# Optimization experiments

Hardware: AMD Instinct MI355X
Metric: run time of the kernel (lower is better)

## Reference

```python
"""Hybrid bidirectional encoder layer: parallel multi-scale pooling mixer and 2-D neighbourhood attention, merged by sigmoid gates, followed by a squared-ReLU MLP.

Inputs:
  x_prompt (BATCH, SEQ, D_MODEL)
  x_sample (DEC_BATCH, DEC_SEQ, D_MODEL)
  per-layer weights stacked along a leading DEPTH axis.
Outputs: (y_prompt (BATCH, SEQ, D_MODEL), y_sample (DEC_BATCH, DEC_SEQ, D_MODEL)).
"""
import jax, jax.numpy as jnp
from jax import lax
import numpy as np

D_MODEL = 1024
BATCH = 8
SEQ = 8192
DEPTH = 1
DEC_BATCH = 8
DEC_SEQ = 2048

GRID_W = 64
POOL_WIDTH = D_MODEL // 2
POOL_GROUPS = 4
POOL_GROUP_W = POOL_WIDTH // POOL_GROUPS
POOL_WINDOWS = (2, 4, 8, 16)
NA_HEADS = 8
NA_HEAD_DIM = 64
NA_WIDTH = NA_HEADS * NA_HEAD_DIM
NA_ROWS_MAX = 8
NA_COLS = 16
NA_KEY_COLS = 2 * NA_COLS
N_COL_BLOCKS = GRID_W // NA_COLS
D_FF = 4 * D_MODEL
N_BRANCH = 2
IN_WIDTH = POOL_WIDTH + 3 * NA_WIDTH + N_BRANCH * D_MODEL
RMS_EPS = 1e-6
NEG_INF = -1e30


def _rmsnorm(x, g):
    xf = x.astype(jnp.float32)
    var = jnp.mean(xf * xf, axis=-1, keepdims=True)
    return (xf * lax.rsqrt(var + RMS_EPS) * g.astype(jnp.float32)).astype(x.dtype)


def _multiscale_pool(p, w_grp, scale):
    """p: (B,S,POOL_WIDTH). Group g: centred mean over POOL_WINDOWS[g] positions minus the token,
    then per-group linear map and per-channel scale."""
    b, s, _ = p.shape
    pf = p.astype(jnp.float32)
    csum = jnp.concatenate([jnp.zeros((b, 1, POOL_WIDTH), jnp.float32), jnp.cumsum(pf, axis=1)], axis=1)
    t = np.arange(s)
    outs = []
    for g, w in enumerate(POOL_WINDOWS):
        lo = np.clip(t - w // 2, 0, s)
        hi = np.clip(t + w // 2, 0, s)
        cnt = jnp.asarray(hi - lo, jnp.float32)[None, :, None]
        sl = slice(g * POOL_GROUP_W, (g + 1) * POOL_GROUP_W)
        cg = csum[..., sl]
        mean = (jnp.take(cg, jnp.asarray(hi), axis=1) - jnp.take(cg, jnp.asarray(lo), axis=1)) / cnt
        outs.append(mean - pf[..., sl])
    pooled = jnp.stack(outs, axis=2).astype(p.dtype)
    mixed = jnp.einsum('bsgc,gcd->bsgd', pooled, w_grp).reshape(b, s, POOL_WIDTH)
    return mixed * scale


def _na_tables(rows):
    """Static index tables for the clamped min(8,ROWS) x 16 neighbourhood."""
    kr = min(NA_ROWS_MAX, rows)
    r = np.arange(rows)
    rs = np.clip(r - kr // 2, 0, rows - kr)
    row_idx = rs[:, None] + np.arange(kr)[None, :]
    dr = row_idx - r[:, None]
    c0 = np.arange(N_COL_BLOCKS) * NA_COLS
    kcs = np.clip(c0 - NA_COLS // 2, 0, GRID_W - NA_KEY_COLS)
    col_idx = kcs[:, None] + np.arange(NA_KEY_COLS)[None, :]
    qcol = c0[:, None] + np.arange(NA_COLS)[None, :]
    cs = np.clip(qcol - NA_COLS // 2, 0, GRID_W - NA_COLS)
    kc = col_idx[:, None, :]
    dc = kc - qcol[:, :, None]
    col_valid = (kc >= cs[..., None]) & (kc < cs[..., None] + NA_COLS)
    return kr, row_idx, dr, col_idx, dc, col_valid


def _neighbourhood_attention(q, k, v, rpb):
    """q,k,v: (B,S,NA_WIDTH) on a (ROWS, GRID_W) grid; rpb: (H, 2*NA_ROWS_MAX-1, 2*NA_COLS-1)."""
    b, s, _ = q.shape
    rows = s // GRID_W
    kr, row_idx, dr, col_idx, dc, col_valid = _na_tables(rows)
    dr_i = jnp.asarray(dr + NA_ROWS_MAX - 1)[:, None, None, :, None]
    dc_i = jnp.asarray(np.clip(dc + NA_COLS - 1, 0, 2 * NA_COLS - 2))[None, :, :, None, :]
    bias = rpb.astype(jnp.float32)[:, dr_i, dc_i]
    bias = jnp.where(jnp.asarray(col_valid)[None, None, :, :, None, :], bias, NEG_INF)
    row_idx_j = jnp.asarray(row_idx)
    col_idx_j = jnp.asarray(col_idx)
    scale = NA_HEAD_DIM ** -0.5
    grid = (b, rows, GRID_W, NA_HEADS, NA_HEAD_DIM)

    def one(args):
        qe, ke, ve = args
        qb = qe.reshape(rows, N_COL_BLOCKS, NA_COLS, NA_HEADS, NA_HEAD_DIM)
        kb = ke[row_idx_j][:, :, col_idx_j]
        vb = ve[row_idx_j][:, :, col_idx_j]
        sc = jnp.einsum('rnqhd,rinjhd->hrnqij', qb, kb,
                        preferred_element_type=jnp.float32) * scale + bias
        sh = sc.shape
        pr = jax.nn.softmax(sc.reshape(sh[:4] + (kr * NA_KEY_COLS,)), axis=-1).reshape(sh)
        o = jnp.einsum('hrnqij,rinjhd->rnqhd', pr.astype(ve.dtype), vb)
        return o.reshape(s, NA_WIDTH)

    return lax.map(one, (q.reshape(grid), k.reshape(grid), v.reshape(grid)))


def _layer(x, norm_mix, w_in, b_gate, w_pool_grp, pool_scale, w_pool_proj, rpb,
           w_na_proj, w_out, norm_mlp, w_ff1, w_ff2):
    xn = _rmsnorm(x, norm_mix)
    z = xn @ w_in
    o1 = POOL_WIDTH
    o2 = o1 + NA_WIDTH
    o3 = o2 + NA_WIDTH
    o4 = o3 + NA_WIDTH
    p, q, k, v, g = z[..., :o1], z[..., o1:o2], z[..., o2:o3], z[..., o3:o4], z[..., o4:]
    gates = jax.nn.sigmoid(g + b_gate)
    g_pool, g_na = gates[..., :D_MODEL], gates[..., D_MODEL:]
    pool_out = _multiscale_pool(p, w_pool_grp, pool_scale) @ w_pool_proj
    na_out = _neighbourhood_attention(q, k, v, rpb) @ w_na_proj
    x = x + (g_pool * pool_out + g_na * na_out) @ w_out
    xn = _rmsnorm(x, norm_mlp)
    hid = jnp.square(jax.nn.relu(xn @ w_ff1))
    return x + hid @ w_ff2


def _trunk(x, norm_mix, w_in, b_gate, w_pool_grp, pool_scale, w_pool_proj, rpb,
           w_na_proj, w_out, norm_mlp, w_ff1, w_ff2, norm_final):
    for l in range(DEPTH):
        x = _layer(x, norm_mix[l], w_in[l], b_gate[l], w_pool_grp[l], pool_scale[l],
                   w_pool_proj[l], rpb[l], w_na_proj[l], w_out[l], norm_mlp[l],
                   w_ff1[l], w_ff2[l])
    return _rmsnorm(x, norm_final)


def setup_inputs(seed: int = 0) -> dict:
    key = jax.random.key(seed)
    ks = jax.random.split(key, 16)
    f32 = jnp.float32
    nrm = lambda k, shape, s: jax.random.normal(k, shape, f32) * s
    return {
        "x_prompt": nrm(ks[0], (BATCH, SEQ, D_MODEL), 1.0),
        "x_sample": nrm(ks[1], (DEC_BATCH, DEC_SEQ, D_MODEL), 1.0),
        "norm_mix": 1.0 + nrm(ks[2], (DEPTH, D_MODEL), 0.02),
        "w_in": nrm(ks[3], (DEPTH, D_MODEL, IN_WIDTH), D_MODEL ** -0.5),
        "b_gate": nrm(ks[4], (DEPTH, N_BRANCH * D_MODEL), 0.1),
        "w_pool_grp": nrm(ks[5], (DEPTH, POOL_GROUPS, POOL_GROUP_W, POOL_GROUP_W), POOL_GROUP_W ** -0.5),
        "pool_scale": 1.0 + nrm(ks[6], (DEPTH, POOL_WIDTH), 0.02),
        "w_pool_proj": nrm(ks[7], (DEPTH, POOL_WIDTH, D_MODEL), POOL_WIDTH ** -0.5),
        "rpb": nrm(ks[8], (DEPTH, NA_HEADS, 2 * NA_ROWS_MAX - 1, 2 * NA_COLS - 1), 0.1),
        "w_na_proj": nrm(ks[9], (DEPTH, NA_WIDTH, D_MODEL), NA_WIDTH ** -0.5),
        "w_out": nrm(ks[10], (DEPTH, D_MODEL, D_MODEL), D_MODEL ** -0.5),
        "norm_mlp": 1.0 + nrm(ks[11], (DEPTH, D_MODEL), 0.02),
        "w_ff1": nrm(ks[12], (DEPTH, D_MODEL, D_FF), D_MODEL ** -0.5),
        "w_ff2": nrm(ks[13], (DEPTH, D_FF, D_MODEL), D_FF ** -0.5),
        "norm_final": 1.0 + nrm(ks[14], (D_MODEL,), 0.02),
    }


def reference(x_prompt, x_sample, norm_mix, w_in, b_gate, w_pool_grp, pool_scale, w_pool_proj,
              rpb, w_na_proj, w_out, norm_mlp, w_ff1, w_ff2, norm_final):
    y_prompt = _trunk(x_prompt, norm_mix, w_in, b_gate, w_pool_grp, pool_scale, w_pool_proj, rpb,
                      w_na_proj, w_out, norm_mlp, w_ff1, w_ff2, norm_final)
    y_sample = _trunk(x_sample, norm_mix, w_in, b_gate, w_pool_grp, pool_scale, w_pool_proj, rpb,
                      w_na_proj, w_out, norm_mlp, w_ff1, w_ff2, norm_final)
    return (y_prompt, y_sample)
```

## Files before the change

kernel.hip:

```cpp
#include <hip/hip_runtime.h>
#include <hip/hip_cooperative_groups.h>
#include <cstdio>
#include <cstdint>
namespace cg = cooperative_groups;
namespace pg8 {
#define PG8_LAS __attribute__((address_space(3)))
typedef unsigned short bf16_t;
typedef short bf16x8 __attribute__((ext_vector_type(8)));
typedef float f32x4 __attribute__((ext_vector_type(4)));
typedef unsigned u32x4 __attribute__((ext_vector_type(4)));
constexpr int BM = 256, BK = 64, HALF = 128, HTB = HALF * BK * 2  , STAGE_BYTES = 8 * HTB, NXCD = 8, WGM = 8;

__host__ __device__ __forceinline__ int lds_byte(int r, int c) { const int st = (r >> 4) * 2 + (c >> 5), rr = r & 15, cc = c & 31, ob = rr * 64 + cc * 2; return st * 1024 + (ob ^ (((ob >> 9) & 1) << 5)); }
__host__ __device__ __forceinline__ void stage_rc(int b, int& R, int& C) { const int st = b / 1024, sb = b % 1024, swz = sb ^ (((sb >> 9) & 1) << 5); R = (st >> 1) * 16 + swz / 64; C = (st & 1) * 32 + (swz % 64) / 2; }
__host__ __device__ __forceinline__ int perm32(int rho) { const int n = rho >> 4, i = rho & 15; return 8 * (i >> 2) + 4 * n + (i & 3); }

struct Unit { int pm, pn; };
struct Gemm { const bf16_t* A; const bf16_t* Bt; int M, N, K; };

struct StaticOrder {
    int nM, nN, nwg, G, c;
    __host__ __device__ void init(int M, int N, int G_, int c_) { nM = M / BM; nN = N / BM; nwg = nM * nN; G = G_; c = c_; }
    __host__ __device__ bool next(int i, Unit& u) const {
        const long L = (long)i * G + c; if (L >= nwg) return false;
        int wgid = (int)L; { const int q = nwg / NXCD, r = nwg % NXCD, xcd = wgid % NXCD, off = wgid / NXCD; wgid = (xcd < r ? xcd * (q + 1) : r * (q + 1) + (xcd - r) * q) + off; }
        const int nig = WGM * nN, gid = wgid / nig, fm = gid * WGM, gsz = (nM - fm) < WGM ? (nM - fm) : WGM;
        u.pm = fm + ((wgid % nig) % gsz); u.pn = (wgid % nig) / gsz; return true;
    }
    __device__ __forceinline__ void a_ready(const Unit&) const {}
    __device__ __forceinline__ void done(const Unit&) const {}
};

__device__ __forceinline__ unsigned cvt_pk_bf16(float lo, float hi) { unsigned r; asm volatile("v_cvt_pk_bf16_f32 %0, %1, %2" : "=v"(r) : "v"(lo), "v"(hi)); return r; }
typedef float f32x2 __attribute__((ext_vector_type(2)));
__device__ __forceinline__ float bf_lo(unsigned w) { return __uint_as_float(w << 16); }
__device__ __forceinline__ float bf_hi(unsigned w) { return __uint_as_float(w & 0xffff0000u); }
__device__ __forceinline__ float sigmoidf_fast(float x) { return __builtin_amdgcn_rcpf(1.0f + __builtin_amdgcn_exp2f(-1.4426950408889634f * x)); }
__device__ __forceinline__ u32x4 pack8(const f32x4 v0, const f32x4 v1) { u32x4 w; w.x = cvt_pk_bf16(v0[0], v0[1]); w.y = cvt_pk_bf16(v0[2], v0[3]); w.z = cvt_pk_bf16(v1[0], v1[1]); w.w = cvt_pk_bf16(v1[2], v1[3]); return w; }
__device__ __forceinline__ void unpack8(const u32x4 w, f32x4& v0, f32x4& v1) { v0 = (f32x4){bf_lo(w.x), bf_hi(w.x), bf_lo(w.y), bf_hi(w.y)}; v1 = (f32x4){bf_lo(w.z), bf_hi(w.z), bf_lo(w.w), bf_hi(w.w)}; }

struct EpiZ {
    static constexpr bool PERM = true, AFTER_DRAIN = false;
    bf16_t* PB; bf16_t* QKV; bf16_t* GT; const float* bgate;
    __device__ __forceinline__ void operator()(const f32x4 (&acc)[2][2][4][2], const Unit& u, int wr, int wc, int fr, int fq) const {
        constexpr size_t MTOK = 81920;
        const int row0 = u.pm * BM + wr * 64 + fr; const bool gate = u.pn >= 8;
        f32x4 bv[2][2];
        const int gcol0 = (u.pn & 7) * BM + wc * 32 + 8 * fq;
#pragma unroll
        for (int bj = 0; bj < 2; ++bj)
#pragma unroll
            for (int n = 0; n < 2; ++n) bv[bj][n] = gate ? *(const f32x4*)(bgate + gcol0 + bj * HALF + 4 * n) : (f32x4){0.f, 0.f, 0.f, 0.f};
        bf16_t* base; size_t rstride, bjstep;
        if (gate) { base = GT + gcol0; rstride = 2048; bjstep = HALF; }
        else if (u.pn < 2) { base = PB + u.pn * BM + wc * 32 + 8 * fq; rstride = 512; bjstep = HALF; }
        else { const int which = (u.pn - 2) >> 1, cw = ((u.pn - 2) & 1) * BM + wc * 32 + 8 * fq;
            base = QKV + (size_t)which * MTOK * 512 + (size_t)(cw >> 6) * MTOK * 64 + (cw & 63); rstride = 64; bjstep = 2 * MTOK * 64; }
#pragma unroll
        for (int ai = 0; ai < 2; ++ai)
#pragma unroll
            for (int m = 0; m < 4; ++m) { bf16_t* rowp = base + (size_t)(row0 + ai * HALF + m * 16) * rstride;
#pragma unroll
                for (int bj = 0; bj < 2; ++bj) { f32x4 v0 = acc[ai][bj][m][0], v1 = acc[ai][bj][m][1];
                    if (gate) { v0 += bv[bj][0]; v1 += bv[bj][1];
#pragma unroll
                        for (int e = 0; e < 4; ++e) { v0[e] = sigmoidf_fast(v0[e]); v1[e] = sigmoidf_fast(v1[e]); } }
                    *(u32x4*)(rowp + bj * bjstep) = pack8(v0, v1); } }
    }
};
template <bool ADD> struct EpiMix {
    static constexpr bool PERM = true, AFTER_DRAIN = false;
    bf16_t* MIX; const bf16_t* GT; int gcol0;
    __device__ __forceinline__ void operator()(const f32x4 (&acc)[2][2][4][2], const Unit& u, int wr, int wc, int fr, int fq) const {
        const int row0 = u.pm * BM + wr * 64 + fr; const int col0 = u.pn * BM + wc * 32 + 8 * fq;
#pragma unroll
        for (int ai = 0; ai < 2; ++ai)
#pragma unroll
            for (int m = 0; m < 4; ++m) { const size_t row = (size_t)(row0 + ai * HALF + m * 16);
#pragma unroll
                for (int bj = 0; bj < 2; ++bj) {
                    const u32x4 gw = *(const u32x4*)(GT + row * 2048 + gcol0 + col0 + bj * HALF);
                    f32x4 g0, g1; unpack8(gw, g0, g1);
                    f32x4 v0 = acc[ai][bj][m][0] * g0, v1 = acc[ai][bj][m][1] * g1;
                    bf16_t* op = MIX + row * 1024 + col0 + bj * HALF;
                    if (ADD) { const u32x4 ow = *(const u32x4*)op; f32x4 o0, o1; unpack8(ow, o0, o1); v0 += o0; v1 += o1; }
                    *(u32x4*)op = pack8(v0, v1); } }
    }
};
template <bool FINAL> struct EpiRes {
    static constexpr bool PERM = true, AFTER_DRAIN = false;
    const float* xa; const float* xb; int msplit;
    float* X1; bf16_t* X1G; const float* gmlp; float* SS;
    __device__ __forceinline__ void operator()(const f32x4 (&acc)[2][2][4][2], const Unit& u, int wr, int wc, int fr, int fq) const {
        const int row0 = u.pm * BM + wr * 64 + fr; const int col0 = u.pn * BM + wc * 32 + 8 * fq;
        const float* xs = (u.pm * BM < msplit) ? xa : xb - (size_t)msplit * 1024;
        f32x4 gv[2][2];
        if (!FINAL) {
#pragma unroll
            for (int bj = 0; bj < 2; ++bj)
#pragma unroll
                for (int n = 0; n < 2; ++n) gv[bj][n] = *(const f32x4*)(gmlp + col0 + bj * HALF + 4 * n);
        }
#pragma unroll
        for (int ai = 0; ai < 2; ++ai)
#pragma unroll
            for (int m = 0; m < 4; ++m) { const size_t row = (size_t)(row0 + ai * HALF + m * 16); float ss = 0.f;
#pragma unroll
                for (int bj = 0; bj < 2; ++bj) { const size_t off = row * 1024 + col0 + bj * HALF;
                    const f32x4 x0 = *(const f32x4*)(xs + off), x1 = *(const f32x4*)(xs + off + 4);
                    const f32x4 v0 = acc[ai][bj][m][0] + x0, v1 = acc[ai][bj][m][1] + x1;
                    *(f32x4*)(X1 + off) = v0; *(f32x4*)(X1 + off + 4) = v1;
                    ss += (v0[0] * v0[0] + v0[1] * v0[1]) + (v0[2] * v0[2] + v0[3] * v0[3]) + (v1[0] * v1[0] + v1[1] * v1[1]) + (v1[2] * v1[2] + v1[3] * v1[3]);
                    if (!FINAL) *(u32x4*)(X1G + off) = pack8(v0 * gv[bj][0], v1 * gv[bj][1]); }
                ss += __shfl_xor(ss, 16); ss += __shfl_xor(ss, 32);
                if (fq == 0) atomicAdd(SS + row, ss); }
    }
};
struct EpiHid {
    static constexpr bool PERM = true, AFTER_DRAIN = false;
    bf16_t* HID; const float* SS; float eps;
    __device__ __forceinline__ void operator()(const f32x4 (&acc)[2][2][4][2], const Unit& u, int wr, int wc, int fr, int fq) const {
        const int row0 = u.pm * BM + wr * 64 + fr; const int col0 = u.pn * BM + wc * 32 + 8 * fq;
#pragma unroll
        for (int ai = 0; ai < 2; ++ai)
#pragma unroll
            for (int m = 0; m < 4; ++m) { const size_t row = (size_t)(row0 + ai * HALF + m * 16);
                const float rs = __builtin_amdgcn_rsqf(SS[row] * (1.0f / 1024.0f) + eps);
#pragma unroll
                for (int bj = 0; bj < 2; ++bj) { f32x4 v0 = acc[ai][bj][m][0] * rs, v1 = acc[ai][bj][m][1] * rs;
#pragma unroll
                    for (int e = 0; e < 4; ++e) { const float a = fmaxf(v0[e], 0.f), b = fmaxf(v1[e], 0.f); v0[e] = a * a; v1[e] = b * b; }
                    *(u32x4*)(HID + row * 4096 + col0 + bj * HALF) = pack8(v0, v1); } }
    }
};

template <class Epi, class Sched, bool ALIGN_EPI = false, bool SP2 = false>
__device__ __forceinline__ void gemm_phase(PG8_LAS unsigned char* lds, const Gemm g, const Sched& S, const Epi& E) {
    const int tid = threadIdx.x, wid = __builtin_amdgcn_readfirstlane(tid >> 6), lane = tid & 63, wr = wid >> 2, wc = wid & 3, fr = lane & 15, fq = lane >> 4;
    const int K = g.K, nt = K / BK;
    unsigned voffA[2], voffB[2];
#pragma unroll
    for (int i = 0; i < 2; ++i) { int R, C; stage_rc(tid * 16 + i * 8192, R, C); const int Rb = Epi::PERM ? ((R & ~31) + perm32(R & 31)) : R;
        voffA[i] = (unsigned)(R * K + C) * 2u; voffB[i] = (unsigned)(Rb * K + C) * 2u; }
    const size_t kstep = (size_t)(BK * 2);
    const size_t hstep = (size_t)HALF * K * 2;
    const size_t tstep = 2 * hstep;
    const unsigned ldsw = (unsigned)wid * 1024u;
    const int aoff = lds_byte(wr * 64 + fr, fq * 8), boff = lds_byte(wc * 32 + fr, fq * 8);
#define PG8_SA(b, h) (((b) * 2 + (h)) * HTB)
#define PG8_SB(b, h) ((4 + (b) * 2 + (h)) * HTB)
#define PG8_STAGE(bufoff, gbase, voff) do { _Pragma("unroll") for (int _i = 0; _i < 2; ++_i) \
        __builtin_amdgcn_global_load_lds((const unsigned*)((const char*)(gbase) + (voff)[_i]), (PG8_LAS unsigned*)(lds + (bufoff) + ldsw + _i * 8192), 16, 0, 0); } while (0)
#define PG8_LDA(dst, b, h) do { _Pragma("unroll") for (int m = 0; m < 4; ++m) _Pragma("unroll") for (int k = 0; k < 2; ++k) dst[m][k] = *(const PG8_LAS bf16x8*)(lds + PG8_SA(b, h) + aoff + m * 2048 + k * 1024); } while (0)
#define PG8_LDB(dst, b, h) do { _Pragma("unroll") for (int n = 0; n < 2; ++n) _Pragma("unroll") for (int k = 0; k < 2; ++k) dst[n][k] = *(const PG8_LAS bf16x8*)(lds + PG8_SB(b, h) + boff + n * 2048 + k * 1024); } while (0)
#define PG8_MMA(ai, bj, At, Bt) do { __builtin_amdgcn_s_setprio(1); _Pragma("unroll") for (int m = 0; m < 4; ++m) _Pragma("unroll") for (int n = 0; n < 2; ++n) _Pragma("unroll") for (int k = 0; k < 2; ++k) \
        acc[ai][bj][m][n] = __builtin_amdgcn_mfma_f32_16x16x32_bf16(Bt[n][k], At[m][k], acc[ai][bj][m][n], 0, 0, 0); __builtin_amdgcn_s_setprio(0); } while (0)
#define PG8_WAIT_V(n) asm volatile("s_waitcnt vmcnt(" #n ")" ::: "memory")
#define PG8_WAIT_L(n) asm volatile("s_waitcnt lgkmcnt(" #n ")" ::: "memory")
#define PG8_BAR __builtin_amdgcn_s_barrier()
#define PG8_SCHED __builtin_amdgcn_sched_barrier(0)
    Unit cur, nxt; int ui = 0;
    if (!S.next(0, cur)) return;
    f32x4 acc[2][2][4][2];
#pragma unroll
    for (int a = 0; a < 2; ++a)
#pragma unroll
        for (int b = 0; b < 2; ++b)
#pragma unroll
            for (int m = 0; m < 4; ++m)
#pragma unroll
                for (int n = 0; n < 2; ++n) acc[a][b][m][n] = (f32x4){0.f, 0.f, 0.f, 0.f};
    bf16x8 At[4][2], B0[2][2], B1[2][2];
    const char* cA = (const char*)g.A + (size_t)cur.pm * tstep; const char* cB = (const char*)g.Bt + (size_t)cur.pn * tstep;
    S.a_ready(cur);
    if constexpr (SP2) {
        PG8_STAGE(PG8_SB(0, 0), cB, voffB); PG8_STAGE(PG8_SB(0, 1), cB + hstep, voffB); PG8_STAGE(PG8_SA(0, 0), cA, voffA); PG8_STAGE(PG8_SA(0, 1), cA + hstep, voffA);
        if (wr == 1) PG8_BAR;
        PG8_WAIT_V(2); PG8_BAR;
        PG8_STAGE(PG8_SB(1, 0), cB + kstep, voffB); PG8_STAGE(PG8_SA(1, 0), cA + kstep, voffA); PG8_STAGE(PG8_SB(1, 1), cB + hstep + kstep, voffB);
        PG8_WAIT_V(6); PG8_BAR;
    } else {
        PG8_STAGE(PG8_SB(0, 0), cB, voffB); PG8_STAGE(PG8_SA(0, 0), cA, voffA); PG8_STAGE(PG8_SB(0, 1), cB + hstep, voffB); PG8_STAGE(PG8_SA(0, 1), cA + hstep, voffA);
        if (wr == 1) PG8_BAR;
        PG8_WAIT_V(4); PG8_BAR;
        PG8_STAGE(PG8_SB(1, 0), cB + kstep, voffB); PG8_STAGE(PG8_SA(1, 0), cA + kstep, voffA); PG8_STAGE(PG8_SB(1, 1), cB + hstep + kstep, voffB);
        PG8_WAIT_V(6); PG8_BAR;
    }
    for (;;) {
        const bool has_next = S.next(ui + 1, nxt);
        const char* nA = has_next ? (const char*)g.A + (size_t)nxt.pm * tstep : cA; const char* nB = has_next ? (const char*)g.Bt + (size_t)nxt.pn * tstep : cB;
        for (int t = 0; t < nt; t += 2) {
            const bool last = (t == nt - 2);
            const char* a1 = cA + (size_t)(t + 1) * kstep;
            const char* a2 = last ? nA : cA + (size_t)(t + 2) * kstep; const char* b2 = last ? nB : cB + (size_t)(t + 2) * kstep;
            const char* a3 = a2 + kstep; const char* b3 = b2 + kstep;
            if (last && has_next) S.a_ready(nxt);
            if constexpr (SP2) {
            PG8_LDB(B0, 0, 0); PG8_LDB(B1, 0, 1); PG8_SCHED; PG8_LDA(At, 0, 0); PG8_STAGE(PG8_SA(1, 1), a1 + hstep, voffA);
            PG8_WAIT_V(8); PG8_WAIT_L(0); PG8_BAR; PG8_MMA(0, 0, At, B0); PG8_MMA(0, 1, At, B1); PG8_BAR; PG8_SCHED;
            PG8_LDA(At, 0, 1); PG8_STAGE(PG8_SB(0, 0), b2, voffB); PG8_STAGE(PG8_SB(0, 1), b2 + hstep, voffB); PG8_STAGE(PG8_SA(0, 0), a2, voffA);
            PG8_WAIT_V(8); PG8_WAIT_L(0); PG8_BAR; PG8_MMA(1, 0, At, B0); PG8_MMA(1, 1, At, B1); PG8_BAR; PG8_SCHED;
            PG8_LDB(B0, 1, 0); PG8_LDB(B1, 1, 1); PG8_SCHED; PG8_LDA(At, 1, 0); PG8_STAGE(PG8_SA(0, 1), a2 + hstep, voffA);
            PG8_WAIT_V(8); PG8_WAIT_L(0); PG8_BAR; PG8_MMA(0, 0, At, B0); PG8_MMA(0, 1, At, B1); PG8_BAR; PG8_SCHED;
            PG8_LDA(At, 1, 1); PG8_STAGE(PG8_SB(1, 0), b3, voffB); PG8_STAGE(PG8_SB(1, 1), b3 + hstep, voffB); PG8_STAGE(PG8_SA(1, 0), a3, voffA);
            PG8_WAIT_V(8); PG8_WAIT_L(0); PG8_BAR; PG8_MMA(1, 0, At, B0); PG8_MMA(1, 1, At, B1); PG8_BAR; PG8_SCHED;
            } else {
            PG8_LDB(B0, 0, 0); PG8_SCHED; PG8_LDA(At, 0, 0); PG8_STAGE(PG8_SA(1, 1), a1 + hstep, voffA);
            PG8_WAIT_L(8); PG8_BAR; PG8_WAIT_L(0); PG8_MMA(0, 0, At, B0); PG8_BAR; PG8_SCHED;
            PG8_LDB(B1, 0, 1); PG8_STAGE(PG8_SB(0, 0), b2, voffB);
            PG8_BAR; PG8_WAIT_L(0); PG8_MMA(0, 1, At, B1); PG8_BAR;
            PG8_LDA(At, 0, 1); PG8_STAGE(PG8_SA(0, 0), a2, voffA);
            PG8_BAR; PG8_WAIT_L(0); PG8_MMA(1, 0, At, B0); PG8_BAR; PG8_SCHED;
            PG8_STAGE(PG8_SB(0, 1), b2 + hstep, voffB);
            PG8_WAIT_V(6); PG8_BAR; PG8_MMA(1, 1, At, B1); PG8_BAR;
            PG8_LDB(B0, 1, 0); PG8_SCHED; PG8_LDA(At, 1, 0); PG8_STAGE(PG8_SA(0, 1), a2 + hstep, voffA);
            PG8_WAIT_L(8); PG8_BAR; PG8_WAIT_L(0); PG8_MMA(0, 0, At, B0); PG8_BAR; PG8_SCHED;
            PG8_LDB(B1, 1, 1); PG8_STAGE(PG8_SB(1, 0), b3, voffB);
            PG8_BAR; PG8_WAIT_L(0); PG8_MMA(0, 1, At, B1); PG8_BAR;
            PG8_LDA(At, 1, 1); PG8_STAGE(PG8_SA(1, 0), a3, voffA);
            PG8_BAR; PG8_WAIT_L(0); PG8_MMA(1, 0, At, B0); PG8_BAR; PG8_SCHED;
            PG8_STAGE(PG8_SB(1, 1), b3 + hstep, voffB);
            PG8_WAIT_V(6); PG8_BAR; PG8_MMA(1, 1, At, B1); PG8_BAR;
            }
        }
        if constexpr (ALIGN_EPI) { if (wr == 0) PG8_BAR; }
        if constexpr (!Epi::AFTER_DRAIN) { E(acc, cur, wr, wc, fr, fq); S.done(cur); }
        if (!has_next) break;
#pragma unroll
        for (int a = 0; a < 2; ++a)
#pragma unroll
            for (int b = 0; b < 2; ++b)
#pragma unroll
                for (int m = 0; m < 4; ++m)
#pragma unroll
                    for (int n = 0; n < 2; ++n) acc[a][b][m][n] = (f32x4){0.f, 0.f, 0.f, 0.f};
        cur = nxt; cA = nA; cB = nB; ++ui;
        if constexpr (ALIGN_EPI) { if (wr == 1) PG8_BAR; }
    }
    PG8_WAIT_V(0);
    if constexpr (!ALIGN_EPI) { if (wr == 0) PG8_BAR; }
    PG8_BAR;
    if constexpr (Epi::AFTER_DRAIN) { E.fused(acc, cur, wr, wc, fr, fq, lds, wid, lane); S.done(cur); }
#undef PG8_SA
#undef PG8_SB
#undef PG8_STAGE
#undef PG8_LDA
#undef PG8_LDB
#undef PG8_MMA
#undef PG8_WAIT_V
#undef PG8_WAIT_L
#undef PG8_BAR
#undef PG8_SCHED
}
}

constexpr int D = 1024, MP = 8 * 8192, MS = 8 * 2048, M = MP + MS, FF = 4096, NZ = 4096, PW = 512, NAW = 512;
constexpr float RMS_EPS = 1e-6f;
constexpr size_t MiB = 1u << 20;
constexpr size_t WS_WIN = 0, WS_WPP = 8 * MiB, WS_WNA = 9 * MiB, WS_WOUT = 10 * MiB, WS_WFF1 = 12 * MiB, WS_WFF2 = 20 * MiB;
constexpr size_t WS_SS1 = 28 * MiB, WS_SS2 = 29 * MiB;
constexpr size_t WS_XN = 32 * MiB;
constexpr size_t WS_POOLED = WS_XN, WS_ATTN = WS_XN + (size_t)M * 512 * 2;
constexpr size_t WS_ZP = 192 * MiB;
constexpr size_t WS_QH = WS_ZP + (size_t)M * 512 * 2;
constexpr size_t WS_GT = 512 * MiB;
constexpr size_t WS_HID = WS_ZP;
constexpr size_t WS_END = 832 * MiB;
static_assert(WS_XN + (size_t)M * 1024 * 2 <= WS_ZP && WS_ZP + (size_t)M * 2048 * 2 <= WS_GT && WS_GT + (size_t)M * 2048 * 2 <= WS_END && WS_HID + (size_t)M * 4096 * 2 <= WS_END, "ws map");

constexpr int NWAVES = 8, LDS_BYTES = 147456;
#define LAS __attribute__((address_space(3)))
typedef unsigned short bf16;
typedef unsigned v4u __attribute__((ext_vector_type(4)));
typedef unsigned v2u __attribute__((ext_vector_type(2)));
typedef float f32x4 __attribute__((ext_vector_type(4)));
typedef short bf16x8 __attribute__((ext_vector_type(8)));
typedef short s16x4 __attribute__((ext_vector_type(4)));
#define LDS_WAIT() asm volatile("s_waitcnt lgkmcnt(0)" ::: "memory")
__device__ __forceinline__ unsigned f2bf(float f) { unsigned u = __builtin_bit_cast(unsigned, f); return (u + 0x7fffu + ((u >> 16) & 1u)) >> 16; }
__device__ __forceinline__ unsigned pk2(float lo, float hi) { return f2bf(lo) | (f2bf(hi) << 16); }
__device__ __forceinline__ float wave_sum(float v) {
#pragma unroll
    for (int o = 1; o < 64; o <<= 1) v += __shfl_xor(v, o);
    return v;
}

struct Args { const float* in[15]; float* out; unsigned char* ws; };

__device__ __forceinline__ void p0_transpose_item(const float* W, int K, int N, bf16* WT, LAS float* scr, int item, int lane) {
    const int nblk = N / 32, kb = item / nblk, nb = item % nblk, k0 = 64 * kb, n0 = 32 * nb;
#pragma unroll 8
    for (int i = 0; i < 32; ++i) { const int kk = 2 * i + (lane >> 5); scr[kk * 33 + (lane & 31)] = W[(size_t)(k0 + kk) * N + n0 + (lane & 31)]; }
    LDS_WAIT(); asm volatile("" ::: "memory");
    const int c = lane & 7;
#pragma unroll
    for (int j = 0; j < 4; ++j) { const int n = (lane >> 3) + 8 * j; const LAS float* s = scr + (8 * c) * 33 + n;
        v4u o; o.x = pk2(s[0 * 33], s[1 * 33]); o.y = pk2(s[2 * 33], s[3 * 33]); o.z = pk2(s[4 * 33], s[5 * 33]); o.w = pk2(s[6 * 33], s[7 * 33]);
        *(v4u*)(WT + (size_t)(n0 + n) * K + k0 + 8 * c) = o; }
    LDS_WAIT(); asm volatile("" ::: "memory");
}

__device__ __forceinline__ void p0_prologue(const Args& a, LAS unsigned char* lds, int gw, int NGW, int wave, int lane) {
    unsigned char* ws = a.ws;
    LAS float* scr = (LAS float*)(lds + wave * 16384);
    constexpr int I_IN = (D / 64) * (NZ / 32), I_NA = (NAW / 64) * (D / 32), I_OUT = (D / 64) * (D / 32), I_F1 = (D / 64) * (FF / 32), I_F2 = (FF / 64) * (D / 32);
    constexpr int NITEMS = I_IN + I_NA + I_OUT + I_F1 + I_F2;
    for (int it = gw; it < NITEMS; it += NGW) {
        int r = it;
        if (r < I_IN) { p0_transpose_item(a.in[3], D, NZ, (bf16*)(ws + WS_WIN), scr, r, lane); continue; } r -= I_IN;
        if (r < I_NA) { p0_transpose_item(a.in[9], NAW, D, (bf16*)(ws + WS_WNA), scr, r, lane); continue; } r -= I_NA;
        if (r < I_OUT) { p0_transpose_item(a.in[10], D, D, (bf16*)(ws + WS_WOUT), scr, r, lane); continue; } r -= I_OUT;
        if (r < I_F1) { p0_transpose_item(a.in[12], D, FF, (bf16*)(ws + WS_WFF1), scr, r, lane); continue; } r -= I_F1;
        p0_transpose_item(a.in[13], FF, D, (bf16*)(ws + WS_WFF2), scr, r, lane);
    }
    {
        const float* wg = a.in[5]; const float* sc = a.in[6]; const float* wp = a.in[7]; bf16* WPP = (bf16*)(ws + WS_WPP);
        for (int it = NGW - 1 - gw; it < 64 * 16; it += NGW) {
            const int cc = it >> 4, nb = it & 15, g = cc >> 4, c0 = (cc & 15) * 8, n = nb * 64 + lane;
            float acc[8];
#pragma unroll
            for (int j = 0; j < 8; ++j) acc[j] = 0.f;
            for (int d = 0; d < 128; ++d) {
                const float pv = wp[(size_t)(g * 128 + d) * D + n] * sc[g * 128 + d];
#pragma unroll
                for (int j = 0; j < 8; ++j) acc[j] += wg[(size_t)(g * 128 + c0 + j) * 128 + d] * pv;
            }
            v4u o; o.x = pk2(acc[0], acc[1]); o.y = pk2(acc[2], acc[3]); o.z = pk2(acc[4], acc[5]); o.w = pk2(acc[6], acc[7]);
            *(v4u*)(WPP + (size_t)n * PW + g * 128 + c0) = o;
        }
    }
    {
        float* ss1 = (float*)(ws + WS_SS1); float* ss2 = (float*)(ws + WS_SS2);
        for (int i = gw * 64 + lane; i < M; i += NGW * 64) { ss1[i] = 0.f; ss2[i] = 0.f; }
    }
    {
        const float* gm = a.in[2]; bf16* XN = (bf16*)(ws + WS_XN);
        f32x4 gv[4];
#pragma unroll
        for (int j = 0; j < 4; ++j) gv[j] = ((const f32x4*)gm)[lane + 64 * j];
        for (int m = gw; m < M; m += NGW) {
            const float* xrow = (m < MP) ? a.in[0] + (size_t)m * D : a.in[1] + (size_t)(m - MP) * D;
            const f32x4* xr = (const f32x4*)xrow + lane;
            f32x4 v[4]; float s = 0.f;
#pragma unroll
            for (int j = 0; j < 4; ++j) { v[j] = xr[64 * j]; s += (v[j].x * v[j].x + v[j].y * v[j].y) + (v[j].z * v[j].z + v[j].w * v[j].w); }
            const float rstd = 1.0f / sqrtf(wave_sum(s) * (1.f / D) + RMS_EPS);
            unsigned long long* o8 = (unsigned long long*)(XN + (size_t)m * D) + lane;
#pragma unroll
            for (int j = 0; j < 4; ++j) { const f32x4 w = v[j] * rstd * gv[j]; o8[64 * j] = (unsigned long long)pk2(w.x, w.y) | ((unsigned long long)pk2(w.z, w.w) << 32); }
        }
    }
}

template <int HW> __device__ __forceinline__ void pool_chunk(const bf16* PB, bf16* POOLED, int m0, int t0, int S, int ch) {
    constexpr int NR = 8 + 2 * HW;
    v4u w[NR];
#pragma unroll
    for (int k = 0; k < NR; ++k) { const int tt = t0 - HW + k; w[k] = (v4u){0u, 0u, 0u, 0u};
        if (tt >= 0 && tt < S) w[k] = *(const v4u*)(PB + (size_t)(m0 - HW + k) * PW + ch); }
    float s[8];
#pragma unroll
    for (int e = 0; e < 8; ++e) s[e] = 0.f;
#pragma unroll
    for (int k = 0; k < 2 * HW; ++k) { s[0] += pg8::bf_lo(w[k].x); s[1] += pg8::bf_hi(w[k].x); s[2] += pg8::bf_lo(w[k].y); s[3] += pg8::bf_hi(w[k].y);
        s[4] += pg8::bf_lo(w[k].z); s[5] += pg8::bf_hi(w[k].z); s[6] += pg8::bf_lo(w[k].w); s[7] += pg8::bf_hi(w[k].w); }
#pragma unroll
    for (int i = 0; i < 8; ++i) {
        const int t = t0 + i; const int lo = (t - HW > 0) ? t - HW : 0, hi = (t + HW < S) ? t + HW : S;
        const float inv = 1.0f / (float)(hi - lo);
        const v4u sf = w[i + HW];
        v4u o; o.x = pk2(s[0] * inv - pg8::bf_lo(sf.x), s[1] * inv - pg8::bf_hi(sf.x)); o.y = pk2(s[2] * inv - pg8::bf_lo(sf.y), s[3] * inv - pg8::bf_hi(sf.y));
        o.z = pk2(s[4] * inv - pg8::bf_lo(sf.z), s[5] * inv - pg8::bf_hi(sf.z)); o.w = pk2(s[6] * inv - pg8::bf_lo(sf.w), s[7] * inv - pg8::bf_hi(sf.w));
        *(v4u*)(POOLED + (size_t)(m0 + i) * PW + ch) = o;
        if (i < 7) { const v4u a = w[i + 2 * HW], b = w[i];
            s[0] += pg8::bf_lo(a.x) - pg8::bf_lo(b.x); s[1] += pg8::bf_hi(a.x) - pg8::bf_hi(b.x); s[2] += pg8::bf_lo(a.y) - pg8::bf_lo(b.y); s[3] += pg8::bf_hi(a.y) - pg8::bf_hi(b.y);
            s[4] += pg8::bf_lo(a.z) - pg8::bf_lo(b.z); s[5] += pg8::bf_hi(a.z) - pg8::bf_hi(b.z); s[6] += pg8::bf_lo(a.w) - pg8::bf_lo(b.w); s[7] += pg8::bf_hi(a.w) - pg8::bf_hi(b.w); }
    }
}
__device__ __forceinline__ void p2_pool(const bf16* PB, bf16* POOLED, int gw, int NGW, int lane) {
    constexpr int NCH = (M / 32) * 4;
    for (int it = gw; it < NCH; it += NGW) {
        const int c32 = it >> 2, gq = (it + (it >> 11)) & 3;
        const int m0 = c32 * 32 + (lane >> 4) * 8, ch = gq * 128 + (lane & 15) * 8;
        int t0, S; if (m0 < MP) { t0 = m0 & 8191; S = 8192; } else { t0 = (m0 - MP) & 2047; S = 2048; }
        if (gq == 0) pool_chunk<1>(PB, POOLED, m0, t0, S, ch);
        else if (gq == 1) pool_chunk<2>(PB, POOLED, m0, t0, S, ch);
        else if (gq == 2) pool_chunk<4>(PB, POOLED, m0, t0, S, ch);
        else pool_chunk<8>(PB, POOLED, m0, t0, S, ch);
    }
}

constexpr int VSTRIDE = 160;
constexpr int VBUF_BYTES = 32 * VSTRIDE;
constexpr int RPB_OFF = 8 * VBUF_BYTES;
__device__ __forceinline__ int na_rs(int r, int rows) { int rs = r - 4; rs = rs < 0 ? 0 : rs; return rs > rows - 8 ? rows - 8 : rs; }
__device__ __forceinline__ void p2_natten(const bf16* QH, const bf16* KH, const bf16* VH, bf16* ATTN, const float* rpb, LAS unsigned char* lds, int blk, int G, int tid, int wave, int lane) {
    LAS float* rp = (LAS float*)(lds + RPB_OFF);
    for (int i = tid; i < 8 * 15 * 31; i += NWAVES * 64) rp[i] = rpb[i] * 1.4426950408889634f;
    __syncthreads();
    const int h = wave, l15 = lane & 15, g = lane >> 4;
    LAS unsigned char* vs = lds + wave * VBUF_BYTES;
    const LAS float* rph = rp + h * 15 * 31;
    const bf16* Qh = QH + (size_t)h * M * 64; const bf16* Kh = KH + (size_t)h * M * 64; const bf16* Vh = VH + (size_t)h * M * 64;
    constexpr int NUNITS = 8 * 4 * 32 + 8 * 4 * 8;
    const int per = (NUNITS + G - 1) / G;
    const int u0 = blk * per, u1 = (u0 + per < NUNITS) ? u0 + per : NUNITS;
    const float C2 = 0.125f * 1.4426950408889634f;
    const LAS unsigned char* trp = vs + (4 * g + (l15 >> 2)) * VSTRIDE + 8 * (l15 & 3);
    for (int u = u0; u < u1; ++u) {
        int seqbase, n, r0, rows;
        if (u < 1024) { seqbase = (u >> 7) * 8192; const int rem = u & 127; n = rem >> 5; r0 = (rem & 31) * 4; rows = 128; }
        else { const int v = u - 1024; seqbase = MP + (v >> 5) * 2048; const int rem = v & 31; n = rem >> 3; r0 = (rem & 7) * 4; rows = 32; }
        int kcs = 16 * n - 8; kcs = kcs < 0 ? 0 : kcs; kcs = kcs > 32 ? 32 : kcs;
        const int qc = 16 * n + l15; int cs = qc - 8; cs = cs < 0 ? 0 : cs; cs = cs > 48 ? 48 : cs;
        int dci[8]; unsigned vmask = 0u;
#pragma unroll
        for (int e = 0; e < 8; ++e) { const int kc = kcs + (e >> 2) * 16 + 4 * g + (e & 3); int d = kc - qc + 15; d = d < 0 ? 0 : d; d = d > 30 ? 30 : d; dci[e] = d;
            if (kc >= cs && kc < cs + 16) vmask |= 1u << e; }
        bf16x8 qf[4][2];
#pragma unroll
        for (int j = 0; j < 4; ++j) { const bf16* qrow = Qh + (size_t)(seqbase + (r0 + j) * 64 + 16 * n + l15) * 64 + 8 * g; qf[j][0] = *(const bf16x8*)qrow; qf[j][1] = *(const bf16x8*)(qrow + 32); }
        f32x4 o[4][4]; float mrun[4], lrun[4];
#pragma unroll
        for (int j = 0; j < 4; ++j) { mrun[j] = -3.0e38f; lrun[j] = 0.f;
#pragma unroll
            for (int dt = 0; dt < 4; ++dt) o[j][dt] = (f32x4){0.f, 0.f, 0.f, 0.f}; }
        const int kr_lo = na_rs(r0, rows), kr_hi = na_rs(r0 + 3, rows) + 7;
        bf16x8 kn[2][2]; v4u vn[4];
        { const size_t tok0 = (size_t)(seqbase + kr_lo * 64 + kcs);
#pragma unroll
          for (int th = 0; th < 2; ++th) { const bf16* krow = Kh + (tok0 + th * 16 + l15) * 64 + 8 * g; kn[th][0] = *(const bf16x8*)krow; kn[th][1] = *(const bf16x8*)(krow + 32); }
#pragma unroll
          for (int it = 0; it < 4; ++it) vn[it] = *(const v4u*)(Vh + tok0 * 64 + (it * 64 + lane) * 8); }
        for (int kr = kr_lo; kr <= kr_hi; ++kr) {
            bf16x8 kf[2][2];
#pragma unroll
            for (int th = 0; th < 2; ++th) { kf[th][0] = kn[th][0]; kf[th][1] = kn[th][1]; }
#pragma unroll
            for (int it = 0; it < 4; ++it) { const int piece = it * 64 + lane; *(LAS v4u*)(vs + (piece >> 3) * VSTRIDE + (piece & 7) * 16) = vn[it]; }
            { const int krn = (kr < kr_hi) ? kr + 1 : kr; const size_t tok0 = (size_t)(seqbase + krn * 64 + kcs);
#pragma unroll
              for (int th = 0; th < 2; ++th) { const bf16* krow = Kh + (tok0 + th * 16 + l15) * 64 + 8 * g; kn[th][0] = *(const bf16x8*)krow; kn[th][1] = *(const bf16x8*)(krow + 32); }
#pragma unroll
              for (int it = 0; it < 4; ++it) vn[it] = *(const v4u*)(Vh + tok0 * 64 + (it * 64 + lane) * 8); }
            LDS_WAIT(); asm volatile("" ::: "memory");
            bf16x8 vf[4];
#pragma unroll
            for (int dt = 0; dt < 4; ++dt) {
                const s16x4 lo = __builtin_bit_cast(s16x4, __builtin_amdgcn_ds_read_tr16_b64_v4i16((LAS s16x4*)(trp + 32 * dt)));
                const s16x4 hi = __builtin_bit_cast(s16x4, __builtin_amdgcn_ds_read_tr16_b64_v4i16((LAS s16x4*)(trp + 32 * dt + 16 * VSTRIDE)));
                vf[dt] = (bf16x8){lo[0], lo[1], lo[2], lo[3], hi[0], hi[1], hi[2], hi[3]};
            }
            LDS_WAIT(); asm volatile("" ::: "memory");
#pragma unroll
            for (int j = 0; j < 4; ++j) {
                const int r = r0 + j, rsj = na_rs(r, rows);
                if (kr >= rsj && kr <= rsj + 7) {
                    f32x4 z = {0.f, 0.f, 0.f, 0.f};
                    f32x4 s0 = __builtin_amdgcn_mfma_f32_16x16x32_bf16(kf[0][0], qf[j][0], z, 0, 0, 0); s0 = __builtin_amdgcn_mfma_f32_16x16x32_bf16(kf[0][1], qf[j][1], s0, 0, 0, 0);
                    f32x4 s1 = __builtin_amdgcn_mfma_f32_16x16x32_bf16(kf[1][0], qf[j][0], z, 0, 0, 0); s1 = __builtin_amdgcn_mfma_f32_16x16x32_bf16(kf[1][1], qf[j][1], s1, 0, 0, 0);
                    const LAS float* brow = rph + (kr - r + 7) * 31;
                    float v[8]; float cmax = -3.0e38f;
#pragma unroll
                    for (int e = 0; e < 8; ++e) { const float sc = (e < 4 ? s0[e & 3] : s1[e & 3]) * C2 + brow[dci[e]]; v[e] = ((vmask >> e) & 1u) ? sc : -3.0e38f; cmax = fmaxf(cmax, v[e]); }
                    cmax = fmaxf(cmax, __shfl_xor(cmax, 16)); cmax = fmaxf(cmax, __shfl_xor(cmax, 32));
                    const float mnew = fmaxf(mrun[j], cmax), alpha = __builtin_amdgcn_exp2f(mrun[j] - mnew); mrun[j] = mnew;
                    float ps = 0.f;
#pragma unroll
                    for (int e = 0; e < 8; ++e) { v[e] = __builtin_amdgcn_exp2f(v[e] - mnew); ps += v[e]; }
                    lrun[j] = lrun[j] * alpha + ps;
                    const v4u pw = {pg8::cvt_pk_bf16(v[0], v[1]), pg8::cvt_pk_bf16(v[2], v[3]), pg8::cvt_pk_bf16(v[4], v[5]), pg8::cvt_pk_bf16(v[6], v[7])};
                    const bf16x8 pf = __builtin_bit_cast(bf16x8, pw);
#pragma unroll
                    for (int dt = 0; dt < 4; ++dt) o[j][dt] = __builtin_amdgcn_mfma_f32_16x16x32_bf16(vf[dt], pf, o[j][dt] * alpha, 0, 0, 0);
                }
            }
        }
#pragma unroll
        for (int j = 0; j < 4; ++j) {
            float l = lrun[j]; l += __shfl_xor(l, 16); l += __shfl_xor(l, 32);
            const float inv = 1.0f / l;
            bf16* orow = ATTN + (size_t)(seqbase + (r0 + j) * 64 + 16 * n + l15) * NAW + h * 64 + 4 * g;
#pragma unroll
            for (int dt = 0; dt < 4; ++dt) { v2u w; w.x = pg8::cvt_pk_bf16(o[j][dt][0] * inv, o[j][dt][1] * inv); w.y = pg8::cvt_pk_bf16(o[j][dt][2] * inv, o[j][dt][3] * inv); *(v2u*)(orow + 16 * dt) = w; }
        }
    }
}

__device__ __forceinline__ void p8_final(float* out, const float* SS2, const float* gf, int gw, int NGW, int lane) {
    f32x4 gv[4];
#pragma unroll
    for (int j = 0; j < 4; ++j) gv[j] = ((const f32x4*)gf)[lane + 64 * j];
    for (int m = gw; m < M; m += NGW) {
        const float rstd = 1.0f / sqrtf(SS2[m] * (1.f / D) + RMS_EPS);
        f32x4* yr = (f32x4*)(out + (size_t)m * D) + lane;
        f32x4 v[4];
#pragma unroll
        for (int j = 0; j < 4; ++j) v[j] = yr[64 * j];
#pragma unroll
        for (int j = 0; j < 4; ++j) yr[64 * j] = v[j] * rstd * gv[j];
    }
}

__global__ void __launch_bounds__(NWAVES * 64, 2) fwd_megakernel(Args args) {
    extern __shared__ __attribute__((aligned(16))) unsigned char lds_raw[];
    cg::grid_group grid = cg::this_grid();
    LAS unsigned char* lds = (LAS unsigned char*)lds_raw;
    const int tid = threadIdx.x, lane = tid & 63, wave = __builtin_amdgcn_readfirstlane(tid >> 6);
    const int G = gridDim.x, blk = blockIdx.x;
    const int gw = blk * NWAVES + wave, NGW = G * NWAVES;
    unsigned char* ws = args.ws;
    bf16* XN = (bf16*)(ws + WS_XN); bf16* ZP = (bf16*)(ws + WS_ZP); bf16* QH = (bf16*)(ws + WS_QH); bf16* GT = (bf16*)(ws + WS_GT);
    bf16* POOLED = (bf16*)(ws + WS_POOLED); bf16* ATTN = (bf16*)(ws + WS_ATTN); bf16* MIX = (bf16*)(ws + WS_ZP);
    bf16* X1G = (bf16*)(ws + WS_XN); bf16* HID = (bf16*)(ws + WS_HID);
    float* SS1 = (float*)(ws + WS_SS1); float* SS2 = (float*)(ws + WS_SS2);

    p0_prologue(args, lds, gw, NGW, wave, lane);
    grid.sync();
    { pg8::Gemm g{XN, (const bf16*)(ws + WS_WIN), M, NZ, D}; pg8::StaticOrder S; S.init(M, NZ, G, blk);
      pg8::EpiZ E{ZP, QH, GT, args.in[4]};
      pg8::gemm_phase<pg8::EpiZ, pg8::StaticOrder, true, true>(lds, g, S, E); }
    grid.sync();
    p2_pool(ZP, POOLED, gw, NGW, lane);
    p2_natten(QH, QH + (size_t)M * 512, QH + (size_t)M * 1024, ATTN, args.in[8], lds, blk, G, tid, wave, lane);
    grid.sync();
    { pg8::Gemm g{POOLED, (const bf16*)(ws + WS_WPP), M, D, PW}; pg8::StaticOrder S; S.init(M, D, G, blk);
      pg8::EpiMix<false> E{MIX, GT, 0};
      pg8::gemm_phase<pg8::EpiMix<false>, pg8::StaticOrder, true, true>(lds, g, S, E); }
    grid.sync();
    { pg8::Gemm g{ATTN, (const bf16*)(ws + WS_WNA), M, D, NAW}; pg8::StaticOrder S; S.init(M, D, G, blk);
      pg8::EpiMix<true> E{MIX, GT, 1024};
      pg8::gemm_phase<pg8::EpiMix<true>, pg8::StaticOrder, true, true>(lds, g, S, E); }
    grid.sync();
    { pg8::Gemm g{MIX, (const bf16*)(ws + WS_WOUT), M, D, D}; pg8::StaticOrder S; S.init(M, D, G, blk);
      pg8::EpiRes<false> E{args.in[0], args.in[1], MP, args.out, X1G, args.in[11], SS1};
      pg8::gemm_phase<pg8::EpiRes<false>, pg8::StaticOrder, true, true>(lds, g, S, E); }
    grid.sync();
    { pg8::Gemm g{X1G, (const bf16*)(ws + WS_WFF1), M, FF, D}; pg8::StaticOrder S; S.init(M, FF, G, blk);
      pg8::EpiHid E{HID, SS1, RMS_EPS};
      pg8::gemm_phase<pg8::EpiHid, pg8::StaticOrder, true, true>(lds, g, S, E); }
    grid.sync();
    { pg8::Gemm g{HID, (const bf16*)(ws + WS_WFF2), M, D, FF}; pg8::StaticOrder S; S.init(M, D, G, blk);
      pg8::EpiRes<true> E{args.out, args.out, M, args.out, nullptr, nullptr, SS2};
      pg8::gemm_phase<pg8::EpiRes<true>, pg8::StaticOrder, true, true>(lds, g, S, E); }
    grid.sync();
    p8_final(args.out, SS2, args.in[14], gw, NGW, lane);
}

extern "C" void kernel_launch(void* const* d_in, const int* in_sizes, int n_in, void* d_out, int out_size, void* d_ws, size_t ws_size, hipStream_t stream) {
    static int grid_blocks = 0;
    if (!grid_blocks) {
        if (n_in != 15 || out_size != M * D || ws_size < WS_END) { fprintf(stderr, "kernel_launch: unexpected shapes (n_in %d out %d ws %zu)\n", n_in, out_size, ws_size); grid_blocks = -1; return; }
        int dev = 0, cus = 0, per_cu = 0;
        (void)hipGetDevice(&dev);
        (void)hipDeviceGetAttribute(&cus, hipDeviceAttributeMultiprocessorCount, dev);
        (void)hipFuncSetAttribute((const void*)fwd_megakernel, hipFuncAttributeMaxDynamicSharedMemorySize, LDS_BYTES);
        (void)hipOccupancyMaxActiveBlocksPerMultiprocessor(&per_cu, (const void*)fwd_megakernel, NWAVES * 64, LDS_BYTES);
        if (per_cu < 1) per_cu = 1;
        grid_blocks = cus * per_cu;
    }
    if (grid_blocks < 0) return;
    Args a{};
    for (int i = 0; i < 15; ++i) a.in[i] = (const float*)d_in[i];
    a.out = (float*)d_out; a.ws = (unsigned char*)d_ws;
    void* kargs[] = {&a};
    hipError_t e = hipLaunchCooperativeKernel((const void*)fwd_megakernel, dim3(grid_blocks), dim3(NWAVES * 64), kargs, LDS_BYTES, stream);
    if (e != hipSuccess) fprintf(stderr, "cooperative launch failed: %s (grid %d)\n", hipGetErrorString(e), grid_blocks);
}
```

Measured before the change: 2.953 ms.

## Merge pool and attention projection GEMMs and fuse final RMSnorm into FF2 epilogue

```diff
diff --git a/kernel.hip b/kernel.hip
--- a/kernel.hip
+++ b/kernel.hip
@@ -42,7 +42,7 @@
 struct EpiZ {
     static constexpr bool PERM = true, AFTER_DRAIN = false;
     bf16_t* PB; bf16_t* QKV; bf16_t* GT; const float* bgate;
-    __device__ __forceinline__ void operator()(const f32x4 (&acc)[2][2][4][2], const Unit& u, int wr, int wc, int fr, int fq) const {
+    __device__ __forceinline__ void operator()(f32x4 (&acc)[2][2][4][2], const Unit& u, int wr, int wc, int fr, int fq) const {
         constexpr size_t MTOK = 81920;
         const int row0 = u.pm * BM + wr * 64 + fr; const bool gate = u.pn >= 8;
         f32x4 bv[2][2];
@@ -68,11 +68,12 @@
                     *(u32x4*)(rowp + bj * bjstep) = pack8(v0, v1); } }
     }
 };
-template <bool ADD> struct EpiMix {
+struct EpiMix {
     static constexpr bool PERM = true, AFTER_DRAIN = false;
-    bf16_t* MIX; const bf16_t* GT; int gcol0;
-    __device__ __forceinline__ void operator()(const f32x4 (&acc)[2][2][4][2], const Unit& u, int wr, int wc, int fr, int fq) const {
-        const int row0 = u.pm * BM + wr * 64 + fr; const int col0 = u.pn * BM + wc * 32 + 8 * fq;
+    bf16_t* MIX; const bf16_t* GT;
+    __device__ __forceinline__ void operator()(f32x4 (&acc)[2][2][4][2], const Unit& u, int wr, int wc, int fr, int fq) const {
+        const bool add = u.pm >= 320; const int pm = add ? u.pm - 320 : u.pm, pn = u.pn & 3, gcol0 = add ? 1024 : 0;
+        const int row0 = pm * BM + wr * 64 + fr; const int col0 = pn * BM + wc * 32 + 8 * fq;
 #pragma unroll
         for (int ai = 0; ai < 2; ++ai)
 #pragma unroll
@@ -83,15 +84,21 @@
                     f32x4 g0, g1; unpack8(gw, g0, g1);
                     f32x4 v0 = acc[ai][bj][m][0] * g0, v1 = acc[ai][bj][m][1] * g1;
                     bf16_t* op = MIX + row * 1024 + col0 + bj * HALF;
-                    if (ADD) { const u32x4 ow = *(const u32x4*)op; f32x4 o0, o1; unpack8(ow, o0, o1); v0 += o0; v1 += o1; }
+                    if (add) { const u32x4 ow = *(const u32x4*)op; f32x4 o0, o1; unpack8(ow, o0, o1); v0 += o0; v1 += o1; }
                     *(u32x4*)op = pack8(v0, v1); } }
     }
+};
+struct PairOrder {
+    StaticOrder base; int dpm, dpn;
+    __host__ __device__ bool next(int i, Unit& u) const { if (!base.next(i >> 1, u)) return false; if (i & 1) { u.pm += dpm; u.pn += dpn; } return true; }
+    __device__ __forceinline__ void a_ready(const Unit&) const {}
+    __device__ __forceinline__ void done(const Unit&) const {}
 };
 template <bool FINAL> struct EpiRes {
     static constexpr bool PERM = true, AFTER_DRAIN = false;
     const float* xa; const float* xb; int msplit;
     float* X1; bf16_t* X1G; const float* gmlp; float* SS;
-    __device__ __forceinline__ void operator()(const f32x4 (&acc)[2][2][4][2], const Unit& u, int wr, int wc, int fr, int fq) const {
+    __device__ __forceinline__ void operator()(f32x4 (&acc)[2][2][4][2], const Unit& u, int wr, int wc, int fr, int fq) const {
         const int row0 = u.pm * BM + wr * 64 + fr; const int col0 = u.pn * BM + wc * 32 + 8 * fq;
         const float* xs = (u.pm * BM < msplit) ? xa : xb - (size_t)msplit * 1024;
         f32x4 gv[2][2];
@@ -119,7 +126,7 @@
 struct EpiHid {
     static constexpr bool PERM = true, AFTER_DRAIN = false;
     bf16_t* HID; const float* SS; float eps;
-    __device__ __forceinline__ void operator()(const f32x4 (&acc)[2][2][4][2], const Unit& u, int wr, int wc, int fr, int fq) const {
+    __device__ __forceinline__ void operator()(f32x4 (&acc)[2][2][4][2], const Unit& u, int wr, int wc, int fr, int fq) const {
         const int row0 = u.pm * BM + wr * 64 + fr; const int col0 = u.pn * BM + wc * 32 + 8 * fq;
 #pragma unroll
         for (int ai = 0; ai < 2; ++ai)
@@ -134,6 +141,43 @@
     }
 };
 
+struct EpiFinal {
+    static constexpr bool PERM = true, AFTER_DRAIN = false;
+    float* OUT; float* SS; unsigned* CNT; const float* gfin; float eps;
+    __device__ __forceinline__ void operator()(f32x4 (&acc)[2][2][4][2], const Unit& u, int wr, int wc, int fr, int fq) const {
+        const int row0 = u.pm * BM + wr * 64 + fr; const int col0 = u.pn * BM + wc * 32 + 8 * fq;
+#pragma unroll
+        for (int ai = 0; ai < 2; ++ai)
+#pragma unroll
+            for (int m = 0; m < 4; ++m) { const size_t row = (size_t)(row0 + ai * HALF + m * 16); float ss = 0.f;
+#pragma unroll
+                for (int bj = 0; bj < 2; ++bj) { const size_t off = row * 1024 + col0 + bj * HALF;
+                    const f32x4 x0 = *(const f32x4*)(OUT + off), x1 = *(const f32x4*)(OUT + off + 4);
+                    const f32x4 v0 = acc[ai][bj][m][0] + x0, v1 = acc[ai][bj][m][1] + x1;
+                    acc[ai][bj][m][0] = v0; acc[ai][bj][m][1] = v1;
+                    ss += (v0[0] * v0[0] + v0[1] * v0[1]) + (v0[2] * v0[2] + v0[3] * v0[3]) + (v1[0] * v1[0] + v1[1] * v1[1]) + (v1[2] * v1[2] + v1[3] * v1[3]); }
+                ss += __shfl_xor(ss, 16); ss += __shfl_xor(ss, 32);
+                if (fq == 0) atomicAdd(SS + row, ss); }
+        asm volatile("s_waitcnt vmcnt(0)" ::: "memory");
+        unsigned* cnt = CNT + 64 * u.pm;
+        if ((fr | fq) == 0) __hip_atomic_fetch_add(cnt, 1u, __ATOMIC_RELAXED, __HIP_MEMORY_SCOPE_AGENT);
+        while (__hip_atomic_load(cnt, __ATOMIC_RELAXED, __HIP_MEMORY_SCOPE_AGENT) < 32u) __builtin_amdgcn_s_sleep(2);
+        asm volatile("" ::: "memory");
+        f32x4 gv[2][2];
+#pragma unroll
+        for (int bj = 0; bj < 2; ++bj)
+#pragma unroll
+            for (int n = 0; n < 2; ++n) gv[bj][n] = *(const f32x4*)(gfin + col0 + bj * HALF + 4 * n);
+#pragma unroll
+        for (int ai = 0; ai < 2; ++ai)
+#pragma unroll
+            for (int m = 0; m < 4; ++m) { const size_t row = (size_t)(row0 + ai * HALF + m * 16);
+                const float rs = 1.0f / sqrtf(__hip_atomic_load(SS + row, __ATOMIC_RELAXED, __HIP_MEMORY_SCOPE_AGENT) * (1.0f / 1024.0f) + eps);
+#pragma unroll
+                for (int bj = 0; bj < 2; ++bj) { const size_t off = row * 1024 + col0 + bj * HALF;
+                    *(f32x4*)(OUT + off) = acc[ai][bj][m][0] * rs * gv[bj][0]; *(f32x4*)(OUT + off + 4) = acc[ai][bj][m][1] * rs * gv[bj][1]; } }
+    }
+};
 template <class Epi, class Sched, bool ALIGN_EPI = false, bool SP2 = false>
 __device__ __forceinline__ void gemm_phase(PG8_LAS unsigned char* lds, const Gemm g, const Sched& S, const Epi& E) {
     const int tid = threadIdx.x, wid = __builtin_amdgcn_readfirstlane(tid >> 6), lane = tid & 63, wr = wid >> 2, wc = wid & 3, fr = lane & 15, fq = lane >> 4;
@@ -258,7 +302,7 @@
 constexpr float RMS_EPS = 1e-6f;
 constexpr size_t MiB = 1u << 20;
 constexpr size_t WS_WIN = 0, WS_WPP = 8 * MiB, WS_WNA = 9 * MiB, WS_WOUT = 10 * MiB, WS_WFF1 = 12 * MiB, WS_WFF2 = 20 * MiB;
-constexpr size_t WS_SS1 = 28 * MiB, WS_SS2 = 29 * MiB;
+constexpr size_t WS_SS1 = 28 * MiB, WS_SS2 = 29 * MiB, WS_CNT = 30 * MiB;
 constexpr size_t WS_XN = 32 * MiB;
 constexpr size_t WS_POOLED = WS_XN, WS_ATTN = WS_XN + (size_t)M * 512 * 2;
 constexpr size_t WS_ZP = 192 * MiB;
@@ -332,6 +376,8 @@
     {
         float* ss1 = (float*)(ws + WS_SS1); float* ss2 = (float*)(ws + WS_SS2);
         for (int i = gw * 64 + lane; i < M; i += NGW * 64) { ss1[i] = 0.f; ss2[i] = 0.f; }
+        unsigned* cnt = (unsigned*)(ws + WS_CNT);
+        for (int i = gw * 64 + lane; i < 320 * 64; i += NGW * 64) cnt[i] = 0u;
     }
     {
         const float* gm = a.in[2]; bf16* XN = (bf16*)(ws + WS_XN);
@@ -524,13 +570,9 @@
     p2_pool(ZP, POOLED, gw, NGW, lane);
     p2_natten(QH, QH + (size_t)M * 512, QH + (size_t)M * 1024, ATTN, args.in[8], lds, blk, G, tid, wave, lane);
     grid.sync();
-    { pg8::Gemm g{POOLED, (const bf16*)(ws + WS_WPP), M, D, PW}; pg8::StaticOrder S; S.init(M, D, G, blk);
-      pg8::EpiMix<false> E{MIX, GT, 0};
-      pg8::gemm_phase<pg8::EpiMix<false>, pg8::StaticOrder, true, true>(lds, g, S, E); }
-    grid.sync();
-    { pg8::Gemm g{ATTN, (const bf16*)(ws + WS_WNA), M, D, NAW}; pg8::StaticOrder S; S.init(M, D, G, blk);
-      pg8::EpiMix<true> E{MIX, GT, 1024};
-      pg8::gemm_phase<pg8::EpiMix<true>, pg8::StaticOrder, true, true>(lds, g, S, E); }
+    { pg8::Gemm g{POOLED, (const bf16*)(ws + WS_WPP), 2 * M, 2 * D, PW}; pg8::PairOrder S; S.base.init(M, D, G, blk); S.dpm = M / 256; S.dpn = D / 256;
+      pg8::EpiMix E{MIX, GT};
+      pg8::gemm_phase<pg8::EpiMix, pg8::PairOrder, true, true>(lds, g, S, E); }
     grid.sync();
     { pg8::Gemm g{MIX, (const bf16*)(ws + WS_WOUT), M, D, D}; pg8::StaticOrder S; S.init(M, D, G, blk);
       pg8::EpiRes<false> E{args.in[0], args.in[1], MP, args.out, X1G, args.in[11], SS1};
@@ -540,11 +582,17 @@
       pg8::EpiHid E{HID, SS1, RMS_EPS};
       pg8::gemm_phase<pg8::EpiHid, pg8::StaticOrder, true, true>(lds, g, S, E); }
     grid.sync();
-    { pg8::Gemm g{HID, (const bf16*)(ws + WS_WFF2), M, D, FF}; pg8::StaticOrder S; S.init(M, D, G, blk);
-      pg8::EpiRes<true> E{args.out, args.out, M, args.out, nullptr, nullptr, SS2};
-      pg8::gemm_phase<pg8::EpiRes<true>, pg8::StaticOrder, true, true>(lds, g, S, E); }
-    grid.sync();
-    p8_final(args.out, SS2, args.in[14], gw, NGW, lane);
+    if (G == 256) {
+      pg8::Gemm g{HID, (const bf16*)(ws + WS_WFF2), M, D, FF}; pg8::StaticOrder S; S.init(M, D, G, blk);
+      pg8::EpiFinal E{args.out, SS2, (unsigned*)(ws + WS_CNT), args.in[14], RMS_EPS};
+      pg8::gemm_phase<pg8::EpiFinal, pg8::StaticOrder, true, true>(lds, g, S, E);
+    } else {
+      { pg8::Gemm g{HID, (const bf16*)(ws + WS_WFF2), M, D, FF}; pg8::StaticOrder S; S.init(M, D, G, blk);
+        pg8::EpiRes<true> E{args.out, args.out, M, args.out, nullptr, nullptr, SS2};
+        pg8::gemm_phase<pg8::EpiRes<true>, pg8::StaticOrder, true, true>(lds, g, S, E); }
+      grid.sync();
+      p8_final(args.out, SS2, args.in[14], gw, NGW, lane);
+    }
 }
 
 extern "C" void kernel_launch(void* const* d_in, const int* in_sizes, int n_in, void* d_out, int out_size, void* d_ws, size_t ws_size, hipStream_t stream) {
```

Result: faster. 2.844 ms (-3.7%).
